# Kernel tuning notes

Measured on AMD Instinct MI355X. Metric: run time of the kernel, lower is better.

## Reference

```python
import math
import jax, jax.numpy as jnp
from jax import lax

D_MODEL = 1024
BATCH = 32
SEQ = 2048
DEPTH = 1
DEC_BATCH = 32
DEC_SEQ = 16
PAST_LEN = 1024

CHUNK = 64
Q_BLOCK = 128
MIX_WIDTH = D_MODEL
ATTN_WIDTH = MIX_WIDTH // 2
CONV_WIDTH = MIX_WIDTH - ATTN_WIDTH
N_HEADS_A = 4
V_HEAD_DIM = ATTN_WIDTH // N_HEADS_A
QK_HEAD_DIM = V_HEAD_DIM // 2
ROT_DIM = QK_HEAD_DIM // 4
ROPE_THETA = 500000.0
SC_WIDTH = 3
N_MEM = 256
N_HEADS_X = 4
X_HEAD_DIM = D_MODEL // N_HEADS_X
D_FF = 2816
FFN_CONV_WIDTH = 3
EPS = 1e-6
Q_COLS = N_HEADS_A * 2 * QK_HEAD_DIM
K_COLS = N_HEADS_A * 2 * QK_HEAD_DIM
V_COLS = N_HEADS_A * V_HEAD_DIM
IN_PROJ = Q_COLS + K_COLS + V_COLS + 3 * CONV_WIDTH


def lambda_init_fn(layer_idx):
    return 0.8 - 0.6 * math.exp(-0.3 * layer_idx)


def rms_norm(x, g):
    xf = x.astype(jnp.float32)
    y = xf * lax.rsqrt(jnp.mean(xf * xf, axis=-1, keepdims=True) + EPS)
    return (y * g.astype(jnp.float32)).astype(x.dtype)


def rope_partial(t, pos):
    half = ROT_DIM // 2
    inv = 1.0 / (ROPE_THETA ** (jnp.arange(half, dtype=jnp.float32) * 2.0 / ROT_DIM))
    ang = pos.astype(jnp.float32)[:, None] * inv[None, :]
    cos = jnp.cos(ang)[None, :, None, None, :]
    sin = jnp.sin(ang)[None, :, None, None, :]
    tr = t[..., :ROT_DIM].astype(jnp.float32)
    x1, x2 = tr[..., :half], tr[..., half:]
    rot = jnp.concatenate([x1 * cos - x2 * sin, x2 * cos + x1 * sin], axis=-1).astype(t.dtype)
    return jnp.concatenate([rot, t[..., ROT_DIM:]], axis=-1)


def causal_dwconv(u, state, w):
    k_w = w.shape[0]
    t_len = u.shape[1]
    full = jnp.concatenate([state.astype(u.dtype), u], axis=1)
    y = w[0] * full[:, 0:t_len]
    for j in range(1, k_w):
        y = y + w[j] * full[:, j:j + t_len]
    return y, full[:, -(k_w - 1):]


def diff_lambda(lq1, lk1, lq2, lk2, lam_init):
    f = jnp.float32
    return (jnp.exp(jnp.sum(lq1.astype(f) * lk1.astype(f)))
            - jnp.exp(jnp.sum(lq2.astype(f) * lk2.astype(f))) + lam_init)


def diff_combine(s, v, lam):
    p = jax.nn.softmax(s, axis=-1)
    a = p[:, :, 0] - lam * p[:, :, 1]
    return jnp.einsum('bhqk,bkhe->bqhe', a.astype(v.dtype), v)


def diff_attn_prompt(q, k, v, lam):
    b, s_len = q.shape[0], q.shape[1]
    nblk = s_len // Q_BLOCK
    scale = QK_HEAD_DIM ** -0.5
    key_chunk = jnp.arange(s_len) // CHUNK
    qb = q.reshape(b, nblk, Q_BLOCK, N_HEADS_A, 2, QK_HEAD_DIM).swapaxes(0, 1)

    def block(args):
        q_blk, i = args
        s = jnp.einsum('bqhmd,bkhmd->bhmqk', q_blk, k,
                       preferred_element_type=jnp.float32) * scale
        q_chunk = (i * Q_BLOCK + jnp.arange(Q_BLOCK)) // CHUNK
        mask = q_chunk[:, None] >= key_chunk[None, :]
        s = jnp.where(mask, s, -jnp.inf)
        return diff_combine(s, v, lam)

    out = lax.map(block, (qb, jnp.arange(nblk)))
    return out.swapaxes(0, 1).reshape(b, s_len, N_HEADS_A, V_HEAD_DIM)


def diff_attn_sample(q, k_all, v_all, lam):
    scale = QK_HEAD_DIM ** -0.5
    s = jnp.einsum('bqhmd,bkhmd->bhmqk', q, k_all,
                   preferred_element_type=jnp.float32) * scale
    return diff_combine(s, v_all, lam)


def mem_kv(mem, g_mem, w_xk, w_xv):
    b, n = mem.shape[0], mem.shape[1]
    m = rms_norm(mem, g_mem)
    mk = (m @ w_xk).reshape(b, n, N_HEADS_X, X_HEAD_DIM)
    mv = (m @ w_xv).reshape(b, n, N_HEADS_X, X_HEAD_DIM)
    return mk, mv


def layer(x, pos, past_k, past_v, sc_state, ffn_state, mem_k, mem_v, lam_init,
          g_mix, w_in, lq1, lk1, lq2, lk2, g_sub, w_sc, w_out,
          g_x, w_xq, w_xo, g_ffn, w_up, w_gate, w_ffconv, w_down):
    b, t_len = x.shape[0], x.shape[1]
    h = rms_norm(x, g_mix)
    proj = h @ w_in
    c1 = Q_COLS
    c2 = c1 + K_COLS
    c3 = c2 + V_COLS
    c4 = c3 + CONV_WIDTH
    c5 = c4 + CONV_WIDTH
    q, k, v, bg, cg, xh = jnp.split(proj, [c1, c2, c3, c4, c5], axis=-1)
    q = rope_partial(q.reshape(b, t_len, N_HEADS_A, 2, QK_HEAD_DIM), pos)
    k = rope_partial(k.reshape(b, t_len, N_HEADS_A, 2, QK_HEAD_DIM), pos)
    v = v.reshape(b, t_len, N_HEADS_A, V_HEAD_DIM)
    lam = diff_lambda(lq1, lk1, lq2, lk2, lam_init)
    if past_k is None:
        o = diff_attn_prompt(q, k, v, lam)
    else:
        k_all = jnp.concatenate([past_k.astype(k.dtype), k], axis=1)
        v_all = jnp.concatenate([past_v.astype(v.dtype), v], axis=1)
        o = diff_attn_sample(q, k_all, v_all, lam)
    o = (rms_norm(o, g_sub) * (1.0 - lam_init)).reshape(b, t_len, ATTN_WIDTH)
    conv_y, new_sc = causal_dwconv(cg * xh, sc_state, w_sc)
    y_sc = bg * conv_y
    x = x + jnp.concatenate([o, y_sc], axis=-1) @ w_out
    hq = (rms_norm(x, g_x) @ w_xq).reshape(b, t_len, N_HEADS_X, X_HEAD_DIM)
    s = jnp.einsum('bthd,bmhd->bhtm', hq, mem_k.astype(hq.dtype),
                   preferred_element_type=jnp.float32) * (X_HEAD_DIM ** -0.5)
    p = jax.nn.softmax(s, axis=-1)
    xo = jnp.einsum('bhtm,bmhd->bthd', p.astype(x.dtype), mem_v.astype(x.dtype))
    x = x + xo.reshape(b, t_len, D_MODEL) @ w_xo
    hf = rms_norm(x, g_ffn)
    u_c, new_ffn = causal_dwconv(hf @ w_up, ffn_state, w_ffconv)
    x = x + (jax.nn.silu(u_c) * (hf @ w_gate)) @ w_down
    return x, k, v, new_sc, new_ffn


def setup_inputs(seed: int = 0) -> dict:
    key = jax.random.key(seed)
    ks = jax.random.split(key, 40)
    f = jnp.float32

    def nrm(i, shape, scale=1.0):
        return jax.random.normal(ks[i], shape, f) * scale

    def gain(i, n):
        return 1.0 + 0.02 * jax.random.normal(ks[i], (DEPTH, n), f)

    return {
        "x_prompt": nrm(0, (BATCH, SEQ, D_MODEL)),
        "x_sample": nrm(1, (DEC_BATCH, DEC_SEQ, D_MODEL)),
        "cache_attn_k": nrm(2, (DEPTH, DEC_BATCH, PAST_LEN, N_HEADS_A, 2, QK_HEAD_DIM)),
        "cache_attn_v": nrm(3, (DEPTH, DEC_BATCH, PAST_LEN, N_HEADS_A, V_HEAD_DIM)),
        "state_short_conv": nrm(4, (DEPTH, DEC_BATCH, SC_WIDTH - 1, CONV_WIDTH)),
        "state_ffn_conv": nrm(5, (DEPTH, DEC_BATCH, FFN_CONV_WIDTH - 1, D_FF)),
        "cache_mem_k": nrm(6, (DEPTH, DEC_BATCH, N_MEM, N_HEADS_X, X_HEAD_DIM)),
        "cache_mem_v": nrm(7, (DEPTH, DEC_BATCH, N_MEM, N_HEADS_X, X_HEAD_DIM)),
        "mem_prompt": nrm(8, (BATCH, N_MEM, D_MODEL)),
        "g_mix": gain(9, D_MODEL),
        "w_in": nrm(10, (DEPTH, D_MODEL, IN_PROJ), D_MODEL ** -0.5),
        "lam_q1": nrm(11, (DEPTH, QK_HEAD_DIM), 0.1),
        "lam_k1": nrm(12, (DEPTH, QK_HEAD_DIM), 0.1),
        "lam_q2": nrm(13, (DEPTH, QK_HEAD_DIM), 0.1),
        "lam_k2": nrm(14, (DEPTH, QK_HEAD_DIM), 0.1),
        "g_sub": gain(15, V_HEAD_DIM),
        "w_sc": nrm(16, (DEPTH, SC_WIDTH, CONV_WIDTH), SC_WIDTH ** -0.5),
        "w_out": nrm(17, (DEPTH, MIX_WIDTH, D_MODEL), MIX_WIDTH ** -0.5),
        "g_mem": gain(18, D_MODEL),
        "g_x": gain(19, D_MODEL),
        "w_xq": nrm(20, (DEPTH, D_MODEL, D_MODEL), D_MODEL ** -0.5),
        "w_xk": nrm(21, (DEPTH, D_MODEL, D_MODEL), D_MODEL ** -0.5),
        "w_xv": nrm(22, (DEPTH, D_MODEL, D_MODEL), D_MODEL ** -0.5),
        "w_xo": nrm(23, (DEPTH, D_MODEL, D_MODEL), D_MODEL ** -0.5),
        "g_ffn": gain(24, D_MODEL),
        "w_up": nrm(25, (DEPTH, D_MODEL, D_FF), D_MODEL ** -0.5),
        "w_gate": nrm(26, (DEPTH, D_MODEL, D_FF), D_MODEL ** -0.5),
        "w_ffconv": nrm(27, (DEPTH, FFN_CONV_WIDTH, D_FF), FFN_CONV_WIDTH ** -0.5),
        "w_down": nrm(28, (DEPTH, D_FF, D_MODEL), D_FF ** -0.5),
        "g_final": 1.0 + 0.02 * jax.random.normal(ks[29], (D_MODEL,), f),
    }


def reference(x_prompt, x_sample, cache_attn_k, cache_attn_v, state_short_conv, state_ffn_conv,
              cache_mem_k, cache_mem_v, mem_prompt,
              g_mix, w_in, lam_q1, lam_k1, lam_q2, lam_k2, g_sub, w_sc, w_out,
              g_mem, g_x, w_xq, w_xk, w_xv, w_xo, g_ffn, w_up, w_gate, w_ffconv, w_down,
              g_final):
    b_p, s_len = x_prompt.shape[0], x_prompt.shape[1]
    b_s, t_len = x_sample.shape[0], x_sample.shape[1]
    past_len = cache_attn_k.shape[2]
    pos_p = jnp.arange(s_len, dtype=jnp.int32)
    pos_s = past_len + jnp.arange(t_len, dtype=jnp.int32)

    hp, hs = x_prompt, x_sample
    kp_l, vp_l, scp_l, ffp_l, mkp_l, mvp_l = [], [], [], [], [], []
    ks_l, vs_l, scs_l, ffs_l = [], [], [], []
    for l in range(DEPTH):
        lam_init = lambda_init_fn(l)
        shared = (g_mix[l], w_in[l], lam_q1[l], lam_k1[l], lam_q2[l], lam_k2[l], g_sub[l],
                  w_sc[l], w_out[l], g_x[l], w_xq[l], w_xo[l], g_ffn[l], w_up[l], w_gate[l],
                  w_ffconv[l], w_down[l])
        mk_p, mv_p = mem_kv(mem_prompt, g_mem[l], w_xk[l], w_xv[l])
        sc0 = jnp.zeros((b_p, SC_WIDTH - 1, CONV_WIDTH), hp.dtype)
        ff0 = jnp.zeros((b_p, FFN_CONV_WIDTH - 1, D_FF), hp.dtype)
        hp, k_p, v_p, sc_p, ff_p = layer(hp, pos_p, None, None, sc0, ff0, mk_p, mv_p,
                                         lam_init, *shared)
        kp_l.append(k_p); vp_l.append(v_p); scp_l.append(sc_p); ffp_l.append(ff_p)
        mkp_l.append(mk_p); mvp_l.append(mv_p)
        hs, k_s, v_s, sc_s, ff_s = layer(hs, pos_s, cache_attn_k[l], cache_attn_v[l],
                                         state_short_conv[l], state_ffn_conv[l],
                                         cache_mem_k[l], cache_mem_v[l], lam_init, *shared)
        ks_l.append(k_s); vs_l.append(v_s); scs_l.append(sc_s); ffs_l.append(ff_s)

    y_prompt = rms_norm(hp, g_final)
    y_sample = rms_norm(hs, g_final)
    return (y_prompt, y_sample,
            jnp.stack(kp_l), jnp.stack(vp_l), jnp.stack(scp_l), jnp.stack(ffp_l),
            jnp.stack(mkp_l), jnp.stack(mvp_l),
            jnp.stack(ks_l), jnp.stack(vs_l), jnp.stack(scs_l), jnp.stack(ffs_l))
```

## Files before the change

### kernel.hip

```cpp
#include <hip/hip_runtime.h>
#include <hip/hip_cooperative_groups.h>
#include <cstdio>
#include <cstdint>
namespace cg = cooperative_groups;

#define LAS __attribute__((address_space(3)))
typedef unsigned short bf16_t;
typedef short bf16x8 __attribute__((ext_vector_type(8)));
typedef short s16x4 __attribute__((ext_vector_type(4)));
typedef float f32x4 __attribute__((ext_vector_type(4)));
typedef float f32x2 __attribute__((ext_vector_type(2)));
typedef float f32x16 __attribute__((ext_vector_type(16)));
typedef unsigned u32x4 __attribute__((ext_vector_type(4)));
typedef unsigned u32x2 __attribute__((ext_vector_type(2)));

constexpr int DM = 1024, NB = 32, SEQ = 2048, DECT = 16, PAST = 1024;
constexpr int MP = NB * SEQ, MS = NB * DECT, RT = MP + MS;
constexpr int NTILE_P = MP / 256, NTILE = RT / 256;
constexpr int NH = 4, QKD = 64, VD = 128, NMEM = 256, XD = 256, DFF = 2816, INP = 3072, CW = 512;
constexpr int MMEM = NB * NMEM;
constexpr float EPS = 1e-6f;
constexpr float LAM_INIT = 0.2f;
constexpr int P1W = 2560;

// ... 311 lines not shown
struct EpiScaleBf16 {
    static constexpr bool PERM = true, EARLY = true;
    typedef Pre8 Pre;
    const float* rs; bf16_t* O; int ldo;
    __device__ __forceinline__ Pre prefetch(const Unit& u, int wr, int wc, int fr, int fq) const { return load8rows(rs, u.pm * 256 + wr * 64 + fr); }
    __device__ __forceinline__ void operator()(Acc& acc, const Unit& u, const Pre& pre, int wr, int wc, int fr, int fq) const {
        const int row0 = u.pm * 256 + wr * 64 + fr, col0 = u.pn * 256 + 32 * wc + 8 * fq;
#pragma unroll
        for (int ai = 0; ai < 2; ++ai)
#pragma unroll
            for (int m = 0; m < 4; ++m) {
                const int row = row0 + ai * 128 + m * 16; const float r = pre.v[ai * 4 + m];
#pragma unroll
                for (int bj = 0; bj < 2; ++bj) *(u32x4*)(O + (size_t)row * ldo + col0 + bj * 128) = pack8(acc[ai][bj][m][0] * r, acc[ai][bj][m][1] * r);
            }
    }
};
struct EpiXScores {
    static constexpr bool PERM = true, EARLY = false;
    typedef PreNone Pre;
    __device__ __forceinline__ Pre prefetch(const Unit&, int, int, int, int) const { return Pre{}; }
    bf16_t* P; float* lp; LAS float* red;
    __device__ __forceinline__ void operator()(Acc& acc, const Unit& u, const Pre&, int wr, int wc, int fr, int fq) const {
        constexpr float C = 0.0625f * 1.4426950408889634f;
        float mx[2][4];
#pragma unroll
        for (int ai = 0; ai < 2; ++ai)
#pragma unroll
            for (int m = 0; m < 4; ++m) {
                float a = -3.0e38f;
#pragma unroll
                for (int bj = 0; bj < 2; ++bj)
#pragma unroll
                    for (int n = 0; n < 2; ++n) { const f32x4 v = acc[ai][bj][m][n]; a = fmaxf(a, fmaxf(fmaxf(v[0], v[1]), fmaxf(v[2], v[3]))); }
                a = xor32_max(xor16_max(a));
                if (fq == 0) red[(ai * 128 + wr * 64 + m * 16 + fr) * 4 + wc] = a;
            }
        EPI_BAR();
#pragma unroll
        for (int ai = 0; ai < 2; ++ai)
#pragma unroll
            for (int m = 0; m < 4; ++m) { const f32x4 r = *(const LAS f32x4*)(red + (ai * 128 + wr * 64 + m * 16 + fr) * 4); mx[ai][m] = fmaxf(fmaxf(r[0], r[1]), fmaxf(r[2], r[3])); }
        const int row0 = u.pm * 256 + wr * 64 + fr, col0 = u.pn * 256 + 32 * wc + 8 * fq;
#pragma unroll
        for (int ai = 0; ai < 2; ++ai)
#pragma unroll
            for (int m = 0; m < 4; ++m) {
                const int row = row0 + ai * 128 + m * 16; const float mc = mx[ai][m] * C; float s = 0.f;
#pragma unroll
                for (int bj = 0; bj < 2; ++bj) {
#pragma unroll
                    for (int j = 0; j < 4; ++j) { acc[ai][bj][m][0][j] = __builtin_amdgcn_exp2f(acc[ai][bj][m][0][j] * C - mc); acc[ai][bj][m][1][j] = __builtin_amdgcn_exp2f(acc[ai][bj][m][1][j] * C - mc); }
                    const u32x4 w = pack8(acc[ai][bj][m][0], acc[ai][bj][m][1]);
                    s += (__uint_as_float(w.x << 16) + __uint_as_float(w.x & 0xffff0000u)) + (__uint_as_float(w.y << 16) + __uint_as_float(w.y & 0xffff0000u))
                       + (__uint_as_float(w.z << 16) + __uint_as_float(w.z & 0xffff0000u)) + (__uint_as_float(w.w << 16) + __uint_as_float(w.w & 0xffff0000u));
                    *(u32x4*)(P + (size_t)row * DM + col0 + bj * 128) = w;
                }
                s = xor32_sum(xor16_sum(s));
                if (fq == 0) lp[(size_t)row * 16 + u.pn * 4 + wc] = s;
                asm volatile("" ::: "memory");
            }
        EPI_BAR();
    }
};
struct EpiXPV {
    static constexpr bool PERM = true, EARLY = false;
    typedef PreNone Pre;
    __device__ __forceinline__ Pre prefetch(const Unit&, int, int, int, int) const { return Pre{}; }
    const float* lp; bf16_t* O;
    __device__ __forceinline__ void operator()(Acc& acc, const Unit& u, const Pre&, int wr, int wc, int fr, int fq) const {
        const int row0 = u.pm * 256 + wr * 64 + fr, col0 = u.pn * 256 + 32 * wc + 8 * fq;
#pragma unroll
        for (int ai = 0; ai < 2; ++ai)
#pragma unroll
            for (int m = 0; m < 4; ++m) {
                const int row = row0 + ai * 128 + m * 16; const f32x4 l4 = *(const f32x4*)(lp + (size_t)row * 16 + u.pn * 4);
                const float rl = 1.0f / ((l4[0] + l4[1]) + (l4[2] + l4[3]));
#pragma unroll
                for (int bj = 0; bj < 2; ++bj) *(u32x4*)(O + (size_t)row * DM + col0 + bj * 128) = pack8(acc[ai][bj][m][0] * rl, acc[ai][bj][m][1] * rl);
            }
    }
};
struct EpiUpGate {
    static constexpr bool PERM = true, EARLY = true;
    struct Pre { float v; };
    const float* rs; const float* wconv;
    const float* state;
    bf16_t* H; float* out;
    float* uh; float* u01; float* g01;
    LAS float* tail;
    __device__ __forceinline__ Pre prefetch(const Unit& u, int wr, int wc, int fr, int fq) const { const int t = ((wr * 4 + wc) << 6) + (fq << 4) + fr; Pre p; p.v = rs[u.pm * 256 + (t & 255)]; return p; }
    __device__ __forceinline__ void operator()(Acc& acc, const Unit& u, const Pre& pre, int wr, int wc, int fr, int fq) const {
        asm volatile("" : "+v"(fr), "+v"(fq));
        const int pm = u.pm, pn = u.pn, row0 = pm * 256 + wr * 64 + fr, cl = 32 * wc + 8 * fq, gc = pn * 128 + cl;
        const bool sample = pm >= NTILE_P;
        LAS float* rsl = tail + 4096;
        { const int t = ((wr * 4 + wc) << 6) + (fq << 4) + fr; if (t < 256) rsl[t] = pre.v; }
        EPI_BAR();
        const f32x4 w00 = *(const f32x4*)(wconv + gc), w01 = *(const f32x4*)(wconv + gc + 4), w10 = *(const f32x4*)(wconv + DFF + gc), w11 = *(const f32x4*)(wconv + DFF + gc + 4),
                    w20 = *(const f32x4*)(wconv + 2 * DFF + gc), w21 = *(const f32x4*)(wconv + 2 * DFF + gc + 4);
#pragma unroll
        for (int ai = 0; ai < 2; ++ai)
#pragma unroll
            for (int m = 0; m < 4; ++m) {
                const int g = ai * 8 + wr * 4 + m; const float r = rsl[ai * 128 + wr * 64 + m * 16 + fr];
#pragma unroll
                for (int bj = 0; bj < 2; ++bj)
#pragma unroll
                    for (int n = 0; n < 2; ++n) acc[ai][bj][m][n] *= r;
                if (fr >= 14) {
                    LAS float* t = tail + (g * 2 + (fr - 14)) * 128 + cl; *(LAS f32x4*)t = acc[ai][0][m][0]; *(LAS f32x4*)(t + 4) = acc[ai][0][m][1];
                    if (sample) { float* o = out + O_FFS + ((size_t)((pm - NTILE_P) * 16 + g) * 2 + (fr - 14)) * DFF + gc; *(f32x4*)o = acc[ai][0][m][0]; *(f32x4*)(o + 4) = acc[ai][0][m][1]; }
                    else if (g == 15) {
                        float* o = uh + ((size_t)pm * 2 + (fr - 14)) * DFF + gc; *(f32x4*)o = acc[ai][0][m][0]; *(f32x4*)(o + 4) = acc[ai][0][m][1];
                        if ((pm & 7) == 7) { float* q = out + O_FFP + ((size_t)(pm >> 3) * 2 + (fr - 14)) * DFF + gc; *(f32x4*)q = acc[ai][0][m][0]; *(f32x4*)(q + 4) = acc[ai][0][m][1]; }
                    }
                }
                if (!sample && g == 0 && fr < 2) {
                    float* o = u01 + ((size_t)pm * 2 + fr) * DFF + gc; *(f32x4*)o = acc[ai][0][m][0]; *(f32x4*)(o + 4) = acc[ai][0][m][1];
                    float* q = g01 + ((size_t)pm * 2 + fr) * DFF + gc; *(f32x4*)q = acc[ai][1][m][0]; *(f32x4*)(q + 4) = acc[ai][1][m][1];
                }
            }
        EPI_BAR();
#pragma unroll
        for (int ai = 0; ai < 2; ++ai)
#pragma unroll
            for (int m = 0; m < 4; ++m) {
                const int row = row0 + ai * 128 + m * 16, g = ai * 8 + wr * 4 + m;
                f32x4 h1[2] = {(f32x4){0.f, 0.f, 0.f, 0.f}, (f32x4){0.f, 0.f, 0.f, 0.f}}, h2[2] = {(f32x4){0.f, 0.f, 0.f, 0.f}, (f32x4){0.f, 0.f, 0.f, 0.f}};
                if (fr < 2) {
                    if (sample) { const float* s = state + (size_t)((pm - NTILE_P) * 16 + g) * 2 * DFF + gc; h2[0] = *(const f32x4*)(s + fr * DFF); h2[1] = *(const f32x4*)(s + fr * DFF + 4); h1[0] = *(const f32x4*)(s + DFF); h1[1] = *(const f32x4*)(s + DFF + 4); }
                    else if (g > 0) { const LAS float* t = tail + ((g - 1) * 2) * 128 + cl; h2[0] = *(const LAS f32x4*)(t + fr * 128); h2[1] = *(const LAS f32x4*)(t + fr * 128 + 4); h1[0] = *(const LAS f32x4*)(t + 128); h1[1] = *(const LAS f32x4*)(t + 132); }
                }
                f32x4 hv[2];
#pragma unroll
                for (int n = 0; n < 2; ++n) {
                    const f32x4 uc = acc[ai][0][m][n]; f32x4 p1, p2;
#pragma unroll
                    for (int j = 0; j < 4; ++j) {
                        p1[j] = __int_as_float(__builtin_amdgcn_update_dpp(__float_as_int(h1[n][j]), __float_as_int(uc[j]), 0x111, 0xf, 0xf, false));
                        p2[j] = __int_as_float(__builtin_amdgcn_update_dpp(__float_as_int(h2[n][j]), __float_as_int(uc[j]), 0x112, 0xf, 0xf, false)); }
                    const f32x4 y = (n == 0 ? w00 : w01) * p2 + (n == 0 ? w10 : w11) * p1 + (n == 0 ? w20 : w21) * uc;
                    const f32x4 t = y * (-1.4426950408889634f); f32x4 d;
#pragma unroll
                    for (int j = 0; j < 4; ++j) d[j] = __builtin_amdgcn_exp2f(t[j]);
                    d = d + 1.0f;
#pragma unroll
                    for (int j = 0; j < 4; ++j) d[j] = __builtin_amdgcn_rcpf(d[j]);
                    hv[n] = (y * d) * acc[ai][1][m][n];
                }
                *(u32x4*)(H + (size_t)row * DFF + gc) = pack8(hv[0], hv[1]);
            }
        EPI_BAR();
    }
};
struct EpiPartialF32 {
    static constexpr bool PERM = false, EARLY = false;
    typedef PreNone Pre;
    float* S;
    __device__ __forceinline__ Pre prefetch(const Unit&, int, int, int, int) const { return Pre{}; }
    __device__ __forceinline__ void operator()(Acc& acc, const Unit& u, const Pre&, int wr, int wc, int fr, int fq) const {
        const int kh = u.pn >> 4, pn = u.pn & 15, row0 = (u.pm - NTILE_P) * 256 + wr * 64 + fr, col0 = pn * 256 + wc * 32 + 4 * fq;
        float* b = S + (size_t)kh * MS * DM + (size_t)row0 * DM + col0;
#pragma unroll
        for (int ai = 0; ai < 2; ++ai)
#pragma unroll
            for (int m = 0; m < 4; ++m)
#pragma unroll
                for (int bj = 0; bj < 2; ++bj)
#pragma unroll
                    for (int n = 0; n < 2; ++n) *(f32x4*)(b + (size_t)(ai * 128 + m * 16) * DM + bj * 128 + n * 16) = acc[ai][bj][m][n];
    }
};
}
namespace dattn {
constexpr int NW = 8, QBLK = 32, KVBLK = 64;
constexpr float SCALE = 0.125f, THR = 8.f;
constexpr int SHM_V = KVBLK * 128 * 2, SHM_K = KVBLK * 128 * 2, SHM_ATTN = 2 * SHM_V + 2 * SHM_K + NW * 64 * 4;
#define KSWZ(row, colB) ((row) * 256 + ((colB) ^ (((row) & 7) << 4)))
#define SBAR() __builtin_amdgcn_sched_barrier(0)
__device__ __forceinline__ int crow(int r, int hi) { return (r & 3) + 8 * (r >> 2) + 4 * hi; }
__device__ __forceinline__ void partialSM(f32x16& p0, f32x16& p1, float& m_reg, float& mn, float& alpha) {
  constexpr float C = SCALE * 1.4426950408889634f;
  float pmax = p0[0];
#pragma unroll
  for (int r = 1; r < 16; ++r) pmax = fmaxf(pmax, p0[r]);
#pragma unroll
  for (int r = 0; r < 16; ++r) pmax = fmaxf(pmax, p1[r]);
// ... 165 lines not shown
}
#undef KSWZ
#undef SBAR
}
namespace misc {
constexpr int SK = PAST + DECT;
__device__ __forceinline__ void sample_attn_unit(int b, int h, int qh, const bf16_t* __restrict__ p1, const float* __restrict__ ck, const float* __restrict__ cv,
                                                 const float* __restrict__ nk, const float* __restrict__ nv, bf16_t* __restrict__ A2, float lam, const float* __restrict__ gsub, char* lds) {
  int tid = threadIdx.x; asm volatile("" : "+v"(tid)); const int lane = tid & 63, wid = tid >> 6;
  float* S = (float*)lds; float* red = (float*)(lds + 66560); float* q = (float*)(lds + 132096); float* st = (float*)(lds + 136192);
  for (int i = tid; i < 1024; i += 512) { const int mp = i >> 9, r = (i >> 6) & 7, d = i & 63;
    q[i] = bf2f(p1[(size_t)(MP + b * DECT + qh * 8 + r) * P1W + h * 128 + mp * 64 + d]); }
  __syncthreads();
  for (int it = tid; it < 2 * SK; it += 512) {
    const int mp = it / SK, key = it - mp * SK;
    const float* kp = key < PAST ? ck + (((size_t)b * PAST + key) * NH + h) * 128 + mp * 64 : nk + ((size_t)(b * DECT + key - PAST)) * 512 + h * 128 + mp * 64;
    float a[8] = {0.f, 0.f, 0.f, 0.f, 0.f, 0.f, 0.f, 0.f};
#pragma unroll 4
    for (int d = 0; d < 64; d += 4) { const f32x4 kv = *(const f32x4*)(kp + d);
#pragma unroll
      for (int r = 0; r < 8; ++r) { const f32x4 qv = *(const f32x4*)(q + (mp * 8 + r) * 64 + d); a[r] += (kv[0] * qv[0] + kv[1] * qv[1]) + (kv[2] * qv[2] + kv[3] * qv[3]); } }
#pragma unroll
    for (int r = 0; r < 8; ++r) S[(mp * 8 + r) * SK + key] = a[r] * 0.125f;
  }
  __syncthreads();
  for (int rr = 0; rr < 2; ++rr) { const int row = wid * 2 + rr; float* s = S + row * SK;
    float mx = -3.0e38f; for (int k = lane; k < SK; k += 64) mx = fmaxf(mx, s[k]); mx = wave_max(mx);
    float sum = 0.f; for (int k = lane; k < SK; k += 64) { const float e = __expf(s[k] - mx); s[k] = e; sum += e; } sum = wave_sum(sum);
    if (lane == 0) st[row] = 1.0f / sum; }
  __syncthreads();
  for (int i = tid; i < 8 * SK; i += 512) { const int r = i / SK, k = i - r * SK; S[r * SK + k] = S[r * SK + k] * st[r] - lam * S[(8 + r) * SK + k] * st[8 + r]; }
  __syncthreads();
  { const int eg = tid & 31, ks = tid >> 5; f32x4 o[8];
#pragma unroll
    for (int r = 0; r < 8; ++r) o[r] = (f32x4){0.f, 0.f, 0.f, 0.f};
    for (int key = ks; key < SK; key += 16) {
      const float* vp = key < PAST ? cv + (((size_t)b * PAST + key) * NH + h) * 128 + eg * 4 : nv + ((size_t)(b * DECT + key - PAST)) * 512 + h * 128 + eg * 4;
      const f32x4 vv = *(const f32x4*)vp;
#pragma unroll
      for (int r = 0; r < 8; ++r) o[r] += vv * S[r * SK + key]; }
#pragma unroll
    for (int r = 0; r < 8; ++r) *(f32x4*)(red + (ks * 8 + r) * 128 + eg * 4) = o[r]; }
  __syncthreads();
  { const int r = wid; float x0 = 0.f, x1 = 0.f;
#pragma unroll
    for (int ks = 0; ks < 16; ++ks) { const f32x2 t = *(const f32x2*)(red + (ks * 8 + r) * 128 + 2 * lane); x0 += t[0]; x1 += t[1]; }
    const float ss = wave_sum(x0 * x0 + x1 * x1); const float rs = rsqrtf(ss * (1.0f / 128.0f) + EPS) * (1.0f - LAM_INIT);
    const unsigned w = cvt_pk_bf16(x0 * rs * gsub[2 * lane], x1 * rs * gsub[2 * lane + 1]);
    *(unsigned*)(A2 + (size_t)(MP + b * DECT + qh * 8 + r) * DM + h * 128 + 2 * lane) = w; }
  __syncthreads();
}

__device__ __forceinline__ void sample_xattn_unit(int b, int h, const bf16_t* __restrict__ HQ, const float* __restrict__ mk, const float* __restrict__ mv, bf16_t* __restrict__ XO, char* lds) {
  int tid = threadIdx.x; asm volatile("" : "+v"(tid)); const int lane = tid & 63, wid = tid >> 6;
  float* q = (float*)lds; float* S = (float*)(lds + 16384);
  for (int i = tid; i < 16 * 256; i += 512) { const int r = i >> 8, d = i & 255; q[i] = bf2f(HQ[(size_t)(MP + b * DECT + r) * DM + h * 256 + d]); }
  __syncthreads();
  { const int key = tid >> 1, qh = tid & 1; const float* kp = mk + (((size_t)b * NMEM + key) * NH + h) * 256;
    float a[8] = {0.f, 0.f, 0.f, 0.f, 0.f, 0.f, 0.f, 0.f};
#pragma unroll 4
    for (int d = 0; d < 256; d += 4) { const f32x4 kv = *(const f32x4*)(kp + d);
#pragma unroll
      for (int r = 0; r < 8; ++r) { const f32x4 qv = *(const f32x4*)(q + (qh * 8 + r) * 256 + d); a[r] += (kv[0] * qv[0] + kv[1] * qv[1]) + (kv[2] * qv[2] + kv[3] * qv[3]); } }
#pragma unroll
    for (int r = 0; r < 8; ++r) S[(qh * 8 + r) * 256 + key] = a[r] * 0.0625f; }
  __syncthreads();
  for (int rr = 0; rr < 2; ++rr) { const int row = wid * 2 + rr; float* s = S + row * 256;
    float v[4]; float mx = -3.0e38f;
#pragma unroll
    for (int i = 0; i < 4; ++i) { v[i] = s[lane + 64 * i]; mx = fmaxf(mx, v[i]); } mx = wave_max(mx);
    float sum = 0.f;
#pragma unroll
    for (int i = 0; i < 4; ++i) { v[i] = __expf(v[i] - mx); sum += v[i]; } sum = wave_sum(sum); const float rl = 1.0f / sum;
#pragma unroll
    for (int i = 0; i < 4; ++i) s[lane + 64 * i] = v[i] * rl; }
  __syncthreads();
  { const int r = tid >> 5, dg = tid & 31; const float* vp = mv + ((size_t)b * NMEM * NH + h) * 256 + dg * 8; f32x4 o0 = {0.f, 0.f, 0.f, 0.f}, o1 = {0.f, 0.f, 0.f, 0.f};
    for (int key = 0; key < NMEM; ++key) { const float p = S[r * 256 + key]; const f32x4 a = *(const f32x4*)(vp + (size_t)key * NH * 256), c = *(const f32x4*)(vp + (size_t)key * NH * 256 + 4); o0 += a * p; o1 += c * p; }
    *(u32x4*)(XO + (size_t)(MP + b * DECT + r) * DM + h * 256 + dg * 8) = epi::pack8(o0, o1); }
  __syncthreads();
}

__device__ __forceinline__ void shortconv_item(int item, const bf16_t* __restrict__ p1, const float* __restrict__ wsc, const float* __restrict__ state, bf16_t* __restrict__ A2) {
  const int cgp = item & 63, chunk = item >> 6, c = cgp * 8, r0 = chunk * 64;
  float w0[8], w1[8], w2[8], um2[8], um1[8];
#pragma unroll
  for (int j = 0; j < 8; ++j) { w0[j] = wsc[c + j]; w1[j] = wsc[CW + c + j]; w2[j] = wsc[2 * CW + c + j]; um2[j] = 0.f; um1[j] = 0.f; }
  const bool sample = r0 >= MP;
  if (!sample && (r0 & (SEQ - 1)) != 0) {
    const u32x4 a = *(const u32x4*)(p1 + (size_t)(r0 - 2) * P1W + 2048 + c), bq = *(const u32x4*)(p1 + (size_t)(r0 - 1) * P1W + 2048 + c);
#pragma unroll
    for (int j = 0; j < 4; ++j) { um2[2 * j] = __uint_as_float(a[j] << 16); um2[2 * j + 1] = __uint_as_float(a[j] & 0xffff0000u); um1[2 * j] = __uint_as_float(bq[j] << 16); um1[2 * j + 1] = __uint_as_float(bq[j] & 0xffff0000u); }
  }
  for (int r = 0; r < 64; ++r) {
    const int row = r0 + r;
    if (sample && ((row - MP) & (DECT - 1)) == 0) { const float* s = state + (size_t)((row - MP) >> 4) * 2 * CW + c;
#pragma unroll
      for (int j = 0; j < 8; ++j) { um2[j] = s[j]; um1[j] = s[CW + j]; } }
    const u32x4 uu = *(const u32x4*)(p1 + (size_t)row * P1W + 2048 + c), gg = *(const u32x4*)(p1 + (size_t)row * P1W + 1536 + c);
    float y[8];
#pragma unroll
    for (int j = 0; j < 4; ++j) {
      const float u0 = __uint_as_float(uu[j] << 16), u1 = __uint_as_float(uu[j] & 0xffff0000u), g0 = __uint_as_float(gg[j] << 16), g1 = __uint_as_float(gg[j] & 0xffff0000u);
      y[2 * j] = g0 * (w0[2 * j] * um2[2 * j] + w1[2 * j] * um1[2 * j] + w2[2 * j] * u0); y[2 * j + 1] = g1 * (w0[2 * j + 1] * um2[2 * j + 1] + w1[2 * j + 1] * um1[2 * j + 1] + w2[2 * j + 1] * u1);
      um2[2 * j] = um1[2 * j]; um2[2 * j + 1] = um1[2 * j + 1]; um1[2 * j] = u0; um1[2 * j + 1] = u1; }
    u32x4 w; w.x = cvt_pk_bf16(y[0], y[1]); w.y = cvt_pk_bf16(y[2], y[3]); w.z = cvt_pk_bf16(y[4], y[5]); w.w = cvt_pk_bf16(y[6], y[7]);
    *(u32x4*)(A2 + (size_t)row * DM + 512 + c) = w;
  }
}
__device__ __forceinline__ void transpose_item(int item, const bf16_t* __restrict__ src, bf16_t* __restrict__ dst, LAS bf16_t* scr, int lane) {
  const int bi = item >> 4, bj = item & 15, r0 = bi * 64, c0 = bj * 64;
  for (int i = 0; i < 64; ++i) scr[i * 66 + lane] = src[(size_t)(r0 + i) * DM + c0 + lane];
  asm volatile("s_waitcnt lgkmcnt(0)" ::: "memory");
  for (int i = 0; i < 64; ++i) dst[(size_t)(c0 + i) * MMEM + r0 + lane] = scr[lane * 66 + i];
  asm volatile("s_waitcnt lgkmcnt(0)" ::: "memory");
}
}
constexpr size_t MiB = 1u << 20;
constexpr size_t WS_SSQ0 = 1 * MiB, WS_SSQM = WS_SSQ0 + 288 * 1024, WS_RS1 = WS_SSQ0 + 320 * 1024, WS_RS2 = WS_SSQ0 + 640 * 1024;
constexpr size_t WS_SSP1 = 2 * MiB, WS_SSP2 = 7 * MiB, WS_SSP3 = 12 * MiB, WS_L4 = 17 * MiB;
constexpr size_t WS_UH = 22 * MiB, WS_U01 = 28 * MiB, WS_G01 = 34 * MiB;
constexpr size_t WS_WIN = 40 * MiB, WS_WOUT = 46 * MiB, WS_WXQ = 48 * MiB, WS_WXKV = 50 * MiB, WS_WXO = 54 * MiB, WS_WUG = 56 * MiB, WS_WDN = 67 * MiB;
constexpr size_t WS_MN = 74 * MiB, WS_MK = 90 * MiB, WS_MV = 106 * MiB, WS_MVT = 122 * MiB;
constexpr size_t WS_XA = 138 * MiB;
constexpr size_t WS_P1 = 268 * MiB;
constexpr size_t WS_A2 = 591 * MiB;
constexpr size_t WS_SPART = WS_MN;
constexpr size_t WS_HQ = WS_P1, WS_P = WS_P1 + 129 * MiB, WS_H = WS_P1;
constexpr size_t WS_END = 720 * MiB;
static_assert(WS_XA + (size_t)RT * DM * 2 <= WS_P1 && WS_P1 + (size_t)RT * P1W * 2 <= WS_A2 && WS_A2 + (size_t)RT * DM * 2 <= WS_END && WS_H + (size_t)RT * DFF * 2 <= WS_END, "ws map");
static_assert(WS_WDN + (size_t)DM * DFF * 2 <= WS_MN && WS_WUG + (size_t)2 * DFF * DM * 2 <= WS_WDN && WS_G01 + (size_t)NTILE_P * 2 * DFF * 4 <= WS_WIN && WS_L4 + (size_t)RT * 16 <= WS_UH && WS_RS2 + (size_t)RT * 4 <= WS_SSP1, "ws map 2");

constexpr int RING_BYTES = 131072, XTRA_OFF = RING_BYTES, BARST_OFF = XTRA_OFF + 20480, LDS_BYTES = 155648;

struct SchedGrid {
    const char* A; const char* B; size_t a_tile, b_tile; int nM, nN, nwg, G, c;
    __device__ __forceinline__ void init(const void* A_, size_t a_tile_, const void* B_, size_t b_tile_, int nM_, int nN_, int G_, int c_) { A = (const char*)A_; B = (const char*)B_; a_tile = a_tile_; b_tile = b_tile_; nM = nM_; nN = nN_; nwg = nM * nN; G = G_; c = c_; }
    __device__ __forceinline__ bool next(int i, pg8::Unit& u) const {
        const long L = (long)i * G + c; if (L >= nwg) return false;
        int wgid = (int)L; { const int q = nwg / 8, r = nwg % 8, xcd = wgid % 8, off = wgid / 8; wgid = (xcd < r ? xcd * (q + 1) : r * (q + 1) + (xcd - r) * q) + off; }
        const int nig = 8 * nN, gid = wgid / nig, fm = gid * 8, gsz = (nM - fm) < 8 ? (nM - fm) : 8;
        u.pm = fm + ((wgid % nig) % gsz); u.pn = (wgid % nig) / gsz; u.A = A + (size_t)u.pm * a_tile; u.B = B + (size_t)u.pn * b_tile; return true;
    }
};
struct SchedX {
    const char* A; const char* B; int G, c; bool pv;
    __device__ __forceinline__ bool next(int i, pg8::Unit& u) const {
        const long L = (long)i * G + c; if (L >= 4 * NTILE_P) return false;
        const int h = (int)(L >> 8), idx = (int)(L & 255), pm = (idx & 7) * 32 + (idx >> 3), b = pm >> 3;
        u.pm = pm; u.pn = h; u.A = A + ((size_t)pm * 256 * DM + h * 256) * 2;
        u.B = pv ? B + ((size_t)h * 256 * MMEM + b * 256) * 2 : B + ((size_t)b * 256 * DM + h * 256) * 2; return true;
    }
};

struct SchedSplitK {
    const char* A; const char* B; int G, c;
    __device__ __forceinline__ bool next(int i, pg8::Unit& u) const {
        const long L = (long)i * G + c; if (L >= 16) return false;
        const int t = (int)(L >> 3), pn = (int)(L >> 1) & 3, kh = (int)L & 1;
        u.pm = NTILE_P + t; u.pn = pn | (kh << 4);
        u.A = A + ((size_t)(NTILE_P + t) * 256 * DFF + kh * (DFF / 2)) * 2; u.B = B + ((size_t)pn * 256 * DFF + kh * (DFF / 2)) * 2; return true;
    }
};

__device__ __forceinline__ void p0_transpose_item(const float* __restrict__ W, int ldw, int K, int kb, int ns, bf16_t* __restrict__ WT, int nd, const float* __restrict__ gain, LAS float* scr, int lane) {
    const int k0 = 64 * kb;
    float wv[32];
#pragma unroll
    for (int i = 0; i < 32; ++i) wv[i] = W[(size_t)(k0 + 2 * i + (lane >> 5)) * ldw + ns + (lane & 31)];
    if (gain) {
#pragma unroll
        for (int i = 0; i < 32; ++i) wv[i] *= gain[k0 + 2 * i + (lane >> 5)]; }
#pragma unroll
    for (int i = 0; i < 32; ++i) scr[(2 * i + (lane >> 5)) * 33 + (lane & 31)] = wv[i];
    asm volatile("s_waitcnt lgkmcnt(0)" ::: "memory");
    const int cc = lane & 7;
#pragma unroll
    for (int j = 0; j < 4; ++j) { const int n = (lane >> 3) + 8 * j; const LAS float* s = scr + (8 * cc) * 33 + n;
        u32x4 o; o.x = cvt_pk_bf16(s[0 * 33], s[1 * 33]); o.y = cvt_pk_bf16(s[2 * 33], s[3 * 33]); o.z = cvt_pk_bf16(s[4 * 33], s[5 * 33]); o.w = cvt_pk_bf16(s[6 * 33], s[7 * 33]);
        *(u32x4*)(WT + (size_t)(nd + n) * K + k0 + 8 * cc) = o; }
    asm volatile("s_waitcnt lgkmcnt(0)" ::: "memory");
}
__device__ __forceinline__ void rows2_to_bf16(const float* __restrict__ x0, const float* __restrict__ x1, bf16_t* __restrict__ o0, bf16_t* __restrict__ o1, float* q0, float* q1, int lane) {
    const f32x4* r0 = (const f32x4*)x0 + lane; const f32x4* r1 = (const f32x4*)x1 + lane; f32x4 v[4], w[4]; float s = 0.f, t = 0.f;
#pragma unroll
    for (int j = 0; j < 4; ++j) { v[j] = __builtin_nontemporal_load(r0 + 64 * j); w[j] = __builtin_nontemporal_load(r1 + 64 * j); }
#pragma unroll
    for (int j = 0; j < 4; ++j) { s += (v[j][0] * v[j][0] + v[j][1] * v[j][1]) + (v[j][2] * v[j][2] + v[j][3] * v[j][3]); t += (w[j][0] * w[j][0] + w[j][1] * w[j][1]) + (w[j][2] * w[j][2] + w[j][3] * w[j][3]); }
    s = wave_sum(s); t = wave_sum(t);
    u32x2* p0 = (u32x2*)o0 + lane; u32x2* p1 = (u32x2*)o1 + lane;
// ... 47 lines not shown
            else XB_SPIN(xb_ld(&bar[XB_TOPGEN]) == tg, bar);
            __builtin_amdgcn_fence(__ATOMIC_ACQUIRE, "agent");
            xb_add(&bar[XB_XGEN(x)], 1u);
            asm volatile("s_waitcnt vmcnt(0)" ::: "memory");
        } else {
            XB_SPIN(xb_ld(&bar[XB_XGEN(x)]) == gen, bar);
            __builtin_amdgcn_fence(__ATOMIC_ACQUIRE, "agent");
            asm volatile("s_waitcnt vmcnt(0)" ::: "memory");
        }
    }
    __syncthreads();
}

struct Args { const float* in[30]; float* out; unsigned char* ws; };
#define PHASE_ARGS() \
    const __attribute__((address_space(4))) Args* ap_ = (const __attribute__((address_space(4))) Args*)__builtin_amdgcn_kernarg_segment_ptr(); asm volatile("" : "+s"(ap_)); \
    unsigned char* const ws = ap_->ws; float* const out = ap_->out; (void)ws; (void)out; \
    int tid = threadIdx.x; asm volatile("" : "+v"(tid)); const int lane = tid & 63, wave = __builtin_amdgcn_readfirstlane(tid >> 6); (void)lane; (void)wave; \
    const int G = gridDim.x, bx = blockIdx.x, vcu = (G % 8 == 0) ? (bx % 8) * (G / 8) + bx / 8 : bx; (void)vcu; \
    const int gw = vcu * 8 + wave, NGW = G * 8; (void)gw; (void)NGW
#define IN(k) (ap_->in[k])
#define WSF(off) ((float*)(ws + (off)))
#define WSB(off) ((bf16_t*)(ws + (off)))

__global__ void __launch_bounds__(512, 2) fwd_kernel(Args a) {
    extern __shared__ __attribute__((aligned(16))) unsigned char lds_raw[];
    LAS unsigned char* const lds = (LAS unsigned char*)lds_raw;
    volatile LAS unsigned* const bst = (volatile LAS unsigned*)(lds + BARST_OFF);
    if (threadIdx.x < 2) bst[threadIdx.x] = 0u;
    __syncthreads();
    { PHASE_ARGS(); if (threadIdx.x == 0) (void)xb_add(&((unsigned*)ws)[XB_XCNT(xb_xcc_id())], 1u); }
#define GRID_BAR() do { PHASE_ARGS(); xcd_barrier((unsigned*)ws, bst); } while (0)

    {
        PHASE_ARGS();
        LAS float* scr = (LAS float*)(lds + wave * 16384);
        constexpr int I_IN = 16 * 96, I_SQ = 16 * 32, I_FF = 16 * 88, I_DN = 44 * 32;
        constexpr int NITEMS = I_IN + 5 * I_SQ + 2 * I_FF + I_DN;
        for (int it = gw; it < NITEMS; it += NGW) {
            int r = it;
            if (r < I_IN) { const int kb = r / 96, nb = r % 96, nd = nb * 32; int ns = nd;
                if (nd >= 2048) { const int T = (nd - 2048) >> 8, w = (nd - 2048) & 255; ns = (w < 128) ? 2048 + 128 * T + w : 2560 + 128 * T + (w - 128); }
                p0_transpose_item(IN(10), INP, DM, kb, ns, WSB(WS_WIN), nd, IN(9), scr, lane); continue; } r -= I_IN;
            if (r < I_SQ) { p0_transpose_item(IN(17), DM, DM, r / 32, (r % 32) * 32, WSB(WS_WOUT), (r % 32) * 32, nullptr, scr, lane); continue; } r -= I_SQ;
            if (r < I_SQ) { p0_transpose_item(IN(20), DM, DM, r / 32, (r % 32) * 32, WSB(WS_WXQ), (r % 32) * 32, IN(19), scr, lane); continue; } r -= I_SQ;
            if (r < I_SQ) { p0_transpose_item(IN(21), DM, DM, r / 32, (r % 32) * 32, WSB(WS_WXKV), (r % 32) * 32, IN(18), scr, lane); continue; } r -= I_SQ;
            if (r < I_SQ) { p0_transpose_item(IN(22), DM, DM, r / 32, (r % 32) * 32, WSB(WS_WXKV), 1024 + (r % 32) * 32, IN(18), scr, lane); continue; } r -= I_SQ;
            if (r < I_SQ) { p0_transpose_item(IN(23), DM, DM, r / 32, (r % 32) * 32, WSB(WS_WXO), (r % 32) * 32, nullptr, scr, lane); continue; } r -= I_SQ;
            if (r < I_FF) { const int kb = r / 88, nb = r % 88; p0_transpose_item(IN(25), DFF, DM, kb, nb * 32, WSB(WS_WUG), 256 * (nb >> 2) + (nb & 3) * 32, IN(24), scr, lane); continue; } r -= I_FF;
            if (r < I_FF) { const int kb = r / 88, nb = r % 88; p0_transpose_item(IN(26), DFF, DM, kb, nb * 32, WSB(WS_WUG), 256 * (nb >> 2) + 128 + (nb & 3) * 32, IN(24), scr, lane); continue; } r -= I_FF;
            p0_transpose_item(IN(28), DM, DFF, r / 32, (r % 32) * 32, WSB(WS_WDN), (r % 32) * 32, nullptr, scr, lane);
        }
        for (int m = 2 * gw; m < RT + MMEM; m += 2 * NGW) {
            const float* src; bf16_t* dst; float* sq;
            if (m < MP) { src = IN(0) + (size_t)m * DM; dst = WSB(WS_XA) + (size_t)m * DM; sq = WSF(WS_SSQ0) + m; }
            else if (m < RT) { src = IN(1) + (size_t)(m - MP) * DM; dst = WSB(WS_XA) + (size_t)m * DM; sq = WSF(WS_SSQ0) + m; }
            else { src = IN(8) + (size_t)(m - RT) * DM; dst = WSB(WS_MN) + (size_t)(m - RT) * DM; sq = WSF(WS_SSQM) + (m - RT); }
            rows2_to_bf16(src, src + DM, dst, dst + DM, sq, sq + 1, lane);
        }
    }
    GRID_BAR();

    {
        PHASE_ARGS();
        pg8::Gemm g{DM, DM, DM};
        { SchedGrid S; S.init(WSB(WS_XA), (size_t)256 * DM * 2, WSB(WS_WIN), (size_t)256 * DM * 2, NTILE, INP / 256, G, bx);
          epi::EpiInProj E{WSF(WS_SSQ0), WSB(WS_P1), out};
          pg8::gemm_phase(lds, g, S, E); }
        { SchedGrid S; S.init(WSB(WS_MN), (size_t)256 * DM * 2, WSB(WS_WXKV), (size_t)256 * DM * 2, MMEM / 256, 8, G, bx);
          epi::EpiMemKV E{WSF(WS_SSQM), WSB(WS_MK), WSB(WS_MV), out};
          pg8::gemm_phase(lds, g, S, E); }
    }
    GRID_BAR();

    {
        PHASE_ARGS();
        float lam;
        { const float a1 = wave_sum(IN(11)[lane] * IN(12)[lane]), a2 = wave_sum(IN(13)[lane] * IN(14)[lane]); lam = __expf(a1) - __expf(a2) + LAM_INIT; }
        for (long L = bx; L < 2048; L += G) {
            const int s = (int)(L >> 8), cc = (int)(L & 255), cv = (cc & 7) * 32 + (cc >> 3), bh = cv >> 1, par = cv & 1, p = 2 * (s >> 1) + par, qb = (s & 1) ? 15 - p : p;
            dattn::unit(bh >> 2, bh & 3, qb, WSB(WS_P1), WSB(WS_A2), lam, IN(15), (LAS char*)lds);
        }
        for (int L = bx; L < 256; L += G) misc::sample_attn_unit(L >> 3, (L >> 1) & 3, L & 1, WSB(WS_P1), IN(2), IN(3), out + O_KS, out + O_VS, WSB(WS_A2), lam, IN(15), (char*)lds_raw);
        for (int it = (vcu * 512 + tid); it < 64 * (RT / 64); it += G * 512) misc::shortconv_item(it, WSB(WS_P1), IN(16), IN(4), WSB(WS_A2));
        __syncthreads();
        { LAS bf16_t* scr = (LAS bf16_t*)(lds + wave * 16384); for (int it = gw; it < 2048; it += NGW) misc::transpose_item(it, WSB(WS_MV), WSB(WS_MVT), scr, lane); }
    }
    GRID_BAR();

    {
        PHASE_ARGS();
        pg8::Gemm g{DM, DM, DM}; SchedGrid S; S.init(WSB(WS_A2), (size_t)256 * DM * 2, WSB(WS_WOUT), (size_t)256 * DM * 2, NTILE, 4, G, bx);
        epi::EpiResidual E{WSB(WS_XA), WSF(WS_SSP1)};
        pg8::gemm_phase(lds, g, S, E);
    }
    GRID_BAR();
    {
        PHASE_ARGS();
        for (int r = bx * 512 + tid; r < RT; r += G * 512) WSF(WS_RS1)[r] = epi::rstd16(WSF(WS_SSP1), r);
    }
    GRID_BAR();
    {
        PHASE_ARGS();
        pg8::Gemm g{DM, DM, DM}; SchedGrid S; S.init(WSB(WS_XA), (size_t)256 * DM * 2, WSB(WS_WXQ), (size_t)256 * DM * 2, NTILE, 4, G, bx);
        epi::EpiScaleBf16 E{WSF(WS_RS1), WSB(WS_HQ), DM};
        pg8::gemm_phase(lds, g, S, E);
    }
    GRID_BAR();
    {
        PHASE_ARGS();
        pg8::Gemm g{DM, DM, 256}; SchedX S{(const char*)WSB(WS_HQ), (const char*)WSB(WS_MK), G, bx, false};
        epi::EpiXScores E{WSB(WS_P), WSF(WS_L4), (LAS float*)(lds + XTRA_OFF)};
        pg8::gemm_phase(lds, g, S, E);
    }
    GRID_BAR();
    {
        PHASE_ARGS();
        pg8::Gemm g{DM, MMEM, 256}; SchedX S{(const char*)WSB(WS_P), (const char*)WSB(WS_MVT), G, bx, true};
        epi::EpiXPV E{WSF(WS_L4), WSB(WS_HQ)};
        pg8::gemm_phase(lds, g, S, E);
        __syncthreads();
        for (int L = G - 1 - bx; L < NB * NH; L += G) misc::sample_xattn_unit(L >> 2, L & 3, WSB(WS_HQ), IN(6), IN(7), WSB(WS_HQ), (char*)lds_raw);
    }
    GRID_BAR();
    {
        PHASE_ARGS();
        pg8::Gemm g{DM, DM, DM}; SchedGrid S; S.init(WSB(WS_HQ), (size_t)256 * DM * 2, WSB(WS_WXO), (size_t)256 * DM * 2, NTILE, 4, G, bx);
        epi::EpiResidual E{WSB(WS_XA), WSF(WS_SSP2)};
        pg8::gemm_phase(lds, g, S, E);
    }
    GRID_BAR();
    {
        PHASE_ARGS();
        for (int r = bx * 512 + tid; r < RT; r += G * 512) WSF(WS_RS2)[r] = epi::rstd16(WSF(WS_SSP2), r);
    }
    GRID_BAR();
    {
        PHASE_ARGS();
        pg8::Gemm g{DM, DM, DM}; SchedGrid S; S.init(WSB(WS_XA), (size_t)256 * DM * 2, WSB(WS_WUG), (size_t)256 * DM * 2, NTILE, 22, G, bx);
        epi::EpiUpGate E{WSF(WS_RS2), IN(27), IN(5), WSB(WS_H), out, WSF(WS_UH), WSF(WS_U01), WSF(WS_G01), (LAS float*)(lds + XTRA_OFF)};
        pg8::gemm_phase(lds, g, S, E);
    }
    GRID_BAR();
    {
        PHASE_ARGS();
        pg8::Gemm g{DFF, DFF, DFF}; SchedGrid S; S.init(WSB(WS_H), (size_t)256 * DFF * 2, WSB(WS_WDN), (size_t)256 * DFF * 2, NTILE_P, 4, G, bx);
        { const float* UH = WSF(WS_UH); const float* U01 = WSF(WS_U01); const float* G01 = WSF(WS_G01); const float* w_ffc = IN(27); bf16_t* HB = WSB(WS_H); pg8::Unit uu;
          for (int i = 0; S.next(i, uu); ++i) { const int pm = uu.pm; if (pm >= NTILE_P || (pm & 7) == 0) continue;
            for (int it = tid; it < 2 * DFF; it += 512) {
                const int r = it / DFF, c = it - r * DFF;
                const float um2 = UH[((size_t)(pm - 1) * 2 + r) * DFF + c];
                const float um1 = (r == 0) ? UH[((size_t)(pm - 1) * 2 + 1) * DFF + c] : U01[((size_t)pm * 2) * DFF + c];
                const float u0 = U01[((size_t)pm * 2 + r) * DFF + c];
                const float y = w_ffc[c] * um2 + w_ffc[DFF + c] * um1 + w_ffc[2 * DFF + c] * u0;
                const float hv = y * __builtin_amdgcn_rcpf(1.0f + __builtin_amdgcn_exp2f(-1.4426950408889634f * y)) * G01[((size_t)pm * 2 + r) * DFF + c];
                HB[(size_t)(pm * 256 + r) * DFF + c] = (bf16_t)(cvt_pk_bf16(hv, 0.f) & 0xffffu);
            } }
          asm volatile("s_waitcnt vmcnt(0)" ::: "memory"); __syncthreads(); }
        epi::EpiResidual E{WSB(WS_XA), WSF(WS_SSP3)};
        pg8::gemm_phase(lds, g, S, E);
        { pg8::Gemm g2{DFF, DFF, DFF / 2}; SchedSplitK S2{(const char*)WSB(WS_H), (const char*)WSB(WS_WDN), G, bx};
          epi::EpiPartialF32 E2{WSF(WS_SPART)};
          pg8::gemm_phase(lds, g2, S2, E2); }
    }
    GRID_BAR();
    {
        PHASE_ARGS();
// ... 54 lines not shown
```

Measured before the change: 2.937 ms.

## Shrink shortconv work items to 8 rows with batched loads; prefetch up-gate rstd into registers

The short-convolution items now cover 8 rows instead of 64. Each thread issues all 10 input-row and 8 gate-row loads at once before computing, which gives eight times more parallel items and more memory-level parallelism than the old serial 64-row loop. Items that start a sequence use the cached state or zero history, and the rest read their two halo rows. The up/gate GEMM epilogue now prefetches the per-row rstd values into registers with load8rows, which drops the LDS staging and an epilogue barrier at the cost of more registers and extra halo reads.

```diff
diff --git a/kernel.hip b/kernel.hip
--- a/kernel.hip
+++ b/kernel.hip
@@ -417,28 +417,24 @@
     }
 };
 struct EpiUpGate {
-    static constexpr bool PERM = true, EARLY = true;
-    struct Pre { float v; };
+    static constexpr bool PERM = true, EARLY = false;
+    typedef Pre8 Pre;
     const float* rs; const float* wconv;
     const float* state;
     bf16_t* H; float* out;
     float* uh; float* u01; float* g01;
     LAS float* tail;
-    __device__ __forceinline__ Pre prefetch(const Unit& u, int wr, int wc, int fr, int fq) const { const int t = ((wr * 4 + wc) << 6) + (fq << 4) + fr; Pre p; p.v = rs[u.pm * 256 + (t & 255)]; return p; }
+    __device__ __forceinline__ Pre prefetch(const Unit& u, int wr, int wc, int fr, int fq) const { return load8rows(rs, u.pm * 256 + wr * 64 + fr); }
     __device__ __forceinline__ void operator()(Acc& acc, const Unit& u, const Pre& pre, int wr, int wc, int fr, int fq) const {
-        asm volatile("" : "+v"(fr), "+v"(fq));
         const int pm = u.pm, pn = u.pn, row0 = pm * 256 + wr * 64 + fr, cl = 32 * wc + 8 * fq, gc = pn * 128 + cl;
         const bool sample = pm >= NTILE_P;
-        LAS float* rsl = tail + 4096;
-        { const int t = ((wr * 4 + wc) << 6) + (fq << 4) + fr; if (t < 256) rsl[t] = pre.v; }
-        EPI_BAR();
         const f32x4 w00 = *(const f32x4*)(wconv + gc), w01 = *(const f32x4*)(wconv + gc + 4), w10 = *(const f32x4*)(wconv + DFF + gc), w11 = *(const f32x4*)(wconv + DFF + gc + 4),
                     w20 = *(const f32x4*)(wconv + 2 * DFF + gc), w21 = *(const f32x4*)(wconv + 2 * DFF + gc + 4);
 #pragma unroll
         for (int ai = 0; ai < 2; ++ai)
 #pragma unroll
             for (int m = 0; m < 4; ++m) {
-                const int g = ai * 8 + wr * 4 + m; const float r = rsl[ai * 128 + wr * 64 + m * 16 + fr];
+                const int g = ai * 8 + wr * 4 + m; const float r = pre.v[ai * 4 + m];
 #pragma unroll
                 for (int bj = 0; bj < 2; ++bj)
 #pragma unroll
@@ -770,30 +766,33 @@
 }
 
 __device__ __forceinline__ void shortconv_item(int item, const bf16_t* __restrict__ p1, const float* __restrict__ wsc, const float* __restrict__ state, bf16_t* __restrict__ A2) {
-  const int cgp = item & 63, chunk = item >> 6, c = cgp * 8, r0 = chunk * 64;
+  const int cgp = item & 63, chunk = item >> 6, c = cgp * 8, r0 = chunk * 8;
+  const bool sample = r0 >= MP;
+  const bool seq_start = sample ? (((r0 - MP) & (DECT - 1)) == 0) : ((r0 & (SEQ - 1)) == 0);
+  u32x4 uu[10], gg[8];
+#pragma unroll
+  for (int r = 0; r < 10; ++r) { const int row = r0 - 2 + r; uu[r] = (r >= 2 || !seq_start) ? *(const u32x4*)(p1 + (size_t)row * P1W + 2048 + c) : (u32x4){0u, 0u, 0u, 0u}; }
+#pragma unroll
+  for (int r = 0; r < 8; ++r) gg[r] = *(const u32x4*)(p1 + (size_t)(r0 + r) * P1W + 1536 + c);
   float w0[8], w1[8], w2[8], um2[8], um1[8];
 #pragma unroll
-  for (int j = 0; j < 8; ++j) { w0[j] = wsc[c + j]; w1[j] = wsc[CW + c + j]; w2[j] = wsc[2 * CW + c + j]; um2[j] = 0.f; um1[j] = 0.f; }
-  const bool sample = r0 >= MP;
-  if (!sample && (r0 & (SEQ - 1)) != 0) {
-    const u32x4 a = *(const u32x4*)(p1 + (size_t)(r0 - 2) * P1W + 2048 + c), bq = *(const u32x4*)(p1 + (size_t)(r0 - 1) * P1W + 2048 + c);
-#pragma unroll
-    for (int j = 0; j < 4; ++j) { um2[2 * j] = __uint_as_float(a[j] << 16); um2[2 * j + 1] = __uint_as_float(a[j] & 0xffff0000u); um1[2 * j] = __uint_as_float(bq[j] << 16); um1[2 * j + 1] = __uint_as_float(bq[j] & 0xffff0000u); }
-  }
-  for (int r = 0; r < 64; ++r) {
-    const int row = r0 + r;
-    if (sample && ((row - MP) & (DECT - 1)) == 0) { const float* s = state + (size_t)((row - MP) >> 4) * 2 * CW + c;
-#pragma unroll
-      for (int j = 0; j < 8; ++j) { um2[j] = s[j]; um1[j] = s[CW + j]; } }
-    const u32x4 uu = *(const u32x4*)(p1 + (size_t)row * P1W + 2048 + c), gg = *(const u32x4*)(p1 + (size_t)row * P1W + 1536 + c);
+  for (int j = 0; j < 8; ++j) { w0[j] = wsc[c + j]; w1[j] = wsc[CW + c + j]; w2[j] = wsc[2 * CW + c + j]; }
+  if (sample && seq_start) { const float* s = state + (size_t)((r0 - MP) >> 4) * 2 * CW + c;
+#pragma unroll
+    for (int j = 0; j < 8; ++j) { um2[j] = s[j]; um1[j] = s[CW + j]; } }
+  else {
+#pragma unroll
+    for (int j = 0; j < 4; ++j) { um2[2 * j] = __uint_as_float(uu[0][j] << 16); um2[2 * j + 1] = __uint_as_float(uu[0][j] & 0xffff0000u); um1[2 * j] = __uint_as_float(uu[1][j] << 16); um1[2 * j + 1] = __uint_as_float(uu[1][j] & 0xffff0000u); } }
+#pragma unroll
+  for (int r = 0; r < 8; ++r) {
     float y[8];
 #pragma unroll
     for (int j = 0; j < 4; ++j) {
-      const float u0 = __uint_as_float(uu[j] << 16), u1 = __uint_as_float(uu[j] & 0xffff0000u), g0 = __uint_as_float(gg[j] << 16), g1 = __uint_as_float(gg[j] & 0xffff0000u);
+      const float u0 = __uint_as_float(uu[r + 2][j] << 16), u1 = __uint_as_float(uu[r + 2][j] & 0xffff0000u), g0 = __uint_as_float(gg[r][j] << 16), g1 = __uint_as_float(gg[r][j] & 0xffff0000u);
       y[2 * j] = g0 * (w0[2 * j] * um2[2 * j] + w1[2 * j] * um1[2 * j] + w2[2 * j] * u0); y[2 * j + 1] = g1 * (w0[2 * j + 1] * um2[2 * j + 1] + w1[2 * j + 1] * um1[2 * j + 1] + w2[2 * j + 1] * u1);
       um2[2 * j] = um1[2 * j]; um2[2 * j + 1] = um1[2 * j + 1]; um1[2 * j] = u0; um1[2 * j + 1] = u1; }
     u32x4 w; w.x = cvt_pk_bf16(y[0], y[1]); w.y = cvt_pk_bf16(y[2], y[3]); w.z = cvt_pk_bf16(y[4], y[5]); w.w = cvt_pk_bf16(y[6], y[7]);
-    *(u32x4*)(A2 + (size_t)row * DM + 512 + c) = w;
+    *(u32x4*)(A2 + (size_t)(r0 + r) * DM + 512 + c) = w;
   }
 }
 __device__ __forceinline__ void transpose_item(int item, const bf16_t* __restrict__ src, bf16_t* __restrict__ dst, LAS bf16_t* scr, int lane) {
@@ -1007,7 +1006,7 @@
             dattn::unit(bh >> 2, bh & 3, qb, WSB(WS_P1), WSB(WS_A2), lam, IN(15), (LAS char*)lds);
         }
         for (int L = bx; L < 256; L += G) misc::sample_attn_unit(L >> 3, (L >> 1) & 3, L & 1, WSB(WS_P1), IN(2), IN(3), out + O_KS, out + O_VS, WSB(WS_A2), lam, IN(15), (char*)lds_raw);
-        for (int it = (vcu * 512 + tid); it < 64 * (RT / 64); it += G * 512) misc::shortconv_item(it, WSB(WS_P1), IN(16), IN(4), WSB(WS_A2));
+        for (int it = (vcu * 512 + tid); it < 64 * (RT / 8); it += G * 512) misc::shortconv_item(it, WSB(WS_P1), IN(16), IN(4), WSB(WS_A2));
         __syncthreads();
         { LAS bf16_t* scr = (LAS bf16_t*)(lds + wave * 16384); for (int it = gw; it < 2048; it += NGW) misc::transpose_item(it, WSB(WS_MV), WSB(WS_MVT), scr, lane); }
     }
```

New measurement: 2.911 ms (median of 2 runs). No clear change (-0.9%).
